# Optimization experiments

Measured on AMD Instinct MI355X. Metric: run time of the kernel, lower is better.

The kernel has to match this reference:

```python
"""Hybrid decoder layer with parallel head groups (Hymba-style integration).

One layer:
  h   = RMSNorm_pre(x)
  p   = h @ W_in                      single combined input projection, columns partitioned:
        [A.q | A.k | A.v | B.c_q | B.c_kv | B.k_rope]
  A   = LongNet-style dilated sliding-window attention (8 heads x 128), partial rotary,
        configs (window, dilation) = (128,1), (512,4), (2048,16), causal, keys gathered by
        stride, the three outputs merged per position/head with weights = softmax denominators
  B   = DeepSeek-V3-style multi-head latent attention (8 heads), low-rank q / kv latents with
        RMSNorm, decoupled shared rotary key, causal, swept over 128-query blocks
  x   = x + RMSNorm_post(concat_heads(A, B) @ W_out)
  x   = x + RMSNorm_post2(W_down relu(RMSNorm_pre2(x) @ W_up)^2)

Inputs: x (BATCH, SEQ, D_MODEL) float32, positions (BATCH, SEQ) int32, per-layer weights
stacked on a leading DEPTH axis. Output: (BATCH, SEQ, D_MODEL).
"""
import jax, jax.numpy as jnp
from jax import lax

D_MODEL = 2048
BATCH = 4
SEQ = 4096
DEPTH = 1

MIX_WIDTH = D_MODEL
HEAD_DIM = 128
DSWA_HEADS = (MIX_WIDTH // 2) // HEAD_DIM
DSWA_CONFIGS = ((128, 1), (512, 4), (2048, 16))
ROT_DIM = HEAD_DIM // 4
ROPE_THETA = 500000.0
MLA_HEADS = (MIX_WIDTH // 2) // HEAD_DIM
Q_LORA_RANK = 512
KV_LORA_RANK = 512
QK_NOPE_DIM = 128
QK_ROPE_DIM = 64
V_HEAD_DIM = 128
D_FF = 4 * D_MODEL
Q_BLOCK = 128
NORM_EPS = 1e-6
NEG_INF = -1e30

A_WIDTH = DSWA_HEADS * HEAD_DIM
IN_SPLITS = (A_WIDTH, 2 * A_WIDTH, 3 * A_WIDTH,
             3 * A_WIDTH + Q_LORA_RANK,
             3 * A_WIDTH + Q_LORA_RANK + KV_LORA_RANK)
IN_COLS = 3 * A_WIDTH + Q_LORA_RANK + KV_LORA_RANK + QK_ROPE_DIM
OUT_ROWS = DSWA_HEADS * HEAD_DIM + MLA_HEADS * V_HEAD_DIM


def _rmsnorm(x, gain):
    xf = x.astype(jnp.float32)
    xf = xf * lax.rsqrt(jnp.mean(xf * xf, axis=-1, keepdims=True) + NORM_EPS)
    return xf.astype(x.dtype) * gain


def _rope(x, positions, rot_dim):
    """Rotate-half rotary on the first rot_dim channels. x (B,S,H,D), positions (B,S)."""
    inv_freq = ROPE_THETA ** (-jnp.arange(0, rot_dim, 2, dtype=jnp.float32) / rot_dim)
    ang = positions.astype(jnp.float32)[..., None] * inv_freq
    cos = jnp.cos(ang)[:, :, None, :]
    sin = jnp.sin(ang)[:, :, None, :]
    xr = x[..., :rot_dim].astype(jnp.float32)
    x1, x2 = xr[..., : rot_dim // 2], xr[..., rot_dim // 2:]
    rot = jnp.concatenate([x1 * cos - x2 * sin, x2 * cos + x1 * sin], axis=-1)
    return jnp.concatenate([rot.astype(x.dtype), x[..., rot_dim:]], axis=-1)


def _dilated_window_attention(q, k, v, window, dilation):
    """Causal dilated sliding window: query t sees t, t-d, t-2d, ..., t-window.
    Keys are gathered by stride (residue classes mod d), then a banded block pattern
    (current + previous 128-block of the strided sequence) is applied.
    q,k,v (B,S,H,D) -> out (B,S,H,D), log-denominator (B,S,H)."""
    B, S, H, D = q.shape
    steps = window // dilation
    span = dilation * Q_BLOCK
    s_pad = -(-S // span) * span
    pad = ((0, 0), (0, s_pad - S), (0, 0), (0, 0))
    q, k, v = jnp.pad(q, pad), jnp.pad(k, pad), jnp.pad(v, pad)
    nb = s_pad // span
    qb = q.reshape(B, nb, Q_BLOCK, dilation, H, D)
    kb = k.reshape(B, nb, Q_BLOCK, dilation, H, D)
    vb = v.reshape(B, nb, Q_BLOCK, dilation, H, D)

    def with_prev(t):
        prev = jnp.pad(t[:, :-1], ((0, 0), (1, 0), (0, 0), (0, 0), (0, 0), (0, 0)))
        return jnp.concatenate([prev, t], axis=2)

    kc, vc = with_prev(kb), with_prev(vb)
    s = jnp.einsum('bniphd,bnjphd->bnphij', qb, kc).astype(jnp.float32) * (D ** -0.5)
    i = jnp.arange(Q_BLOCK)[:, None]
    j = jnp.arange(2 * Q_BLOCK)[None, :]
    dist = i + Q_BLOCK - j
    band = (dist >= 0) & (dist <= steps)
    first = (jnp.arange(nb) == 0)[:, None, None] & (j < Q_BLOCK)[None]
    mask = band[None] & ~first
    s = jnp.where(mask[None, :, None, None], s, NEG_INF)
    m = jnp.max(s, axis=-1, keepdims=True)
    p = jnp.exp(s - m)
    denom = jnp.sum(p, axis=-1, keepdims=True)
    o = jnp.einsum('bnphij,bnjphd->bniphd', (p / denom).astype(v.dtype), vc)
    lse = (m + jnp.log(denom))[..., 0]
    o = o.reshape(B, s_pad, H, D)[:, :S]
    lse = jnp.transpose(lse, (0, 1, 4, 2, 3)).reshape(B, s_pad, H)[:, :S]
    return o, lse


def _causal_block_attention(q, k, v, scale):
    """Dense causal attention swept over 128-query blocks. q,k (B,S,H,Dk), v (B,S,H,Dv)."""
    B, S, H, Dk = q.shape
    nb = S // Q_BLOCK
    qb = q.reshape(B, nb, Q_BLOCK, H, Dk).transpose(1, 0, 2, 3, 4)
    key_pos = jnp.arange(S)

    def one_block(args):
        n, qn = args
        s = jnp.einsum('bqhd,bkhd->bhqk', qn, k).astype(jnp.float32) * scale
        q_pos = n * Q_BLOCK + jnp.arange(Q_BLOCK)
        s = jnp.where((key_pos[None, :] <= q_pos[:, None])[None, None], s, NEG_INF)
        p = jax.nn.softmax(s, axis=-1)
        return jnp.einsum('bhqk,bkhd->bqhd', p.astype(v.dtype), v)

    o = lax.map(one_block, (jnp.arange(nb), qb))
    return o.transpose(1, 0, 2, 3, 4).reshape(B, S, H, v.shape[-1])


def setup_inputs(seed: int = 0) -> dict:
    key = jax.random.key(seed)
    ks = jax.random.split(key, 16)
    f32 = jnp.float32

    def w(k, shape, fan_in):
        return jax.random.normal(k, shape, f32) * (fan_in ** -0.5)

    def gain(k, n):
        return 1.0 + 0.05 * jax.random.normal(k, (DEPTH, n), f32)

    x = jax.random.normal(ks[0], (BATCH, SEQ, D_MODEL), f32)
    offset = jax.random.randint(ks[1], (BATCH, 1), 0, 2048, dtype=jnp.int32)
    positions = offset + jnp.arange(SEQ, dtype=jnp.int32)[None, :]
    return {
        "x": x,
        "positions": positions,
        "norm_attn_pre": gain(ks[2], D_MODEL),
        "norm_attn_post": gain(ks[3], D_MODEL),
        "w_in": w(ks[4], (DEPTH, D_MODEL, IN_COLS), D_MODEL),
        "q_latent_norm": gain(ks[5], Q_LORA_RANK),
        "kv_latent_norm": gain(ks[6], KV_LORA_RANK),
        "w_uq": w(ks[7], (DEPTH, Q_LORA_RANK, MLA_HEADS * (QK_NOPE_DIM + QK_ROPE_DIM)), Q_LORA_RANK),
        "w_ukv": w(ks[8], (DEPTH, KV_LORA_RANK, MLA_HEADS * (QK_NOPE_DIM + V_HEAD_DIM)), KV_LORA_RANK),
        "w_out": w(ks[9], (DEPTH, OUT_ROWS, D_MODEL), OUT_ROWS),
        "norm_mlp_pre": gain(ks[10], D_MODEL),
        "norm_mlp_post": gain(ks[11], D_MODEL),
        "w_up": w(ks[12], (DEPTH, D_MODEL, D_FF), D_MODEL),
        "w_down": w(ks[13], (DEPTH, D_FF, D_MODEL), D_FF),
    }


def reference(x, positions, norm_attn_pre, norm_attn_post, w_in, q_latent_norm,
              kv_latent_norm, w_uq, w_ukv, w_out, norm_mlp_pre, norm_mlp_post,
              w_up, w_down):
    B, S, _ = x.shape
    for layer in range(DEPTH):
        h = _rmsnorm(x, norm_attn_pre[layer])
        proj = h @ w_in[layer]
        a_q, a_k, a_v, c_q, c_kv, k_r = jnp.split(proj, IN_SPLITS, axis=-1)

        a_q = _rope(a_q.reshape(B, S, DSWA_HEADS, HEAD_DIM), positions, ROT_DIM)
        a_k = _rope(a_k.reshape(B, S, DSWA_HEADS, HEAD_DIM), positions, ROT_DIM)
        a_v = a_v.reshape(B, S, DSWA_HEADS, HEAD_DIM)
        outs, lses = [], []
        for window, dilation in DSWA_CONFIGS:
            o, lse = _dilated_window_attention(a_q, a_k, a_v, window, dilation)
            outs.append(o)
            lses.append(lse)
        alpha = jax.nn.softmax(jnp.stack(lses, axis=0), axis=0)
        a_out = jnp.sum(alpha[..., None].astype(a_v.dtype) * jnp.stack(outs, axis=0), axis=0)

        c_q = _rmsnorm(c_q, q_latent_norm[layer])
        q_b = (c_q @ w_uq[layer]).reshape(B, S, MLA_HEADS, QK_NOPE_DIM + QK_ROPE_DIM)
        q_nope, q_rope = q_b[..., :QK_NOPE_DIM], q_b[..., QK_NOPE_DIM:]
        q_rope = _rope(q_rope, positions, QK_ROPE_DIM)
        c_kv = _rmsnorm(c_kv, kv_latent_norm[layer])
        kv = (c_kv @ w_ukv[layer]).reshape(B, S, MLA_HEADS, QK_NOPE_DIM + V_HEAD_DIM)
        k_nope, v_b = kv[..., :QK_NOPE_DIM], kv[..., QK_NOPE_DIM:]
        k_rope = _rope(k_r[:, :, None, :], positions, QK_ROPE_DIM)
        q_full = jnp.concatenate([q_nope, q_rope], axis=-1)
        k_full = jnp.concatenate(
            [k_nope, jnp.broadcast_to(k_rope, (B, S, MLA_HEADS, QK_ROPE_DIM))], axis=-1)
        b_out = _causal_block_attention(q_full, k_full, v_b,
                                        (QK_NOPE_DIM + QK_ROPE_DIM) ** -0.5)

        mixed = jnp.concatenate([a_out.reshape(B, S, DSWA_HEADS * HEAD_DIM),
                                 b_out.reshape(B, S, MLA_HEADS * V_HEAD_DIM)], axis=-1)
        x = x + _rmsnorm(mixed @ w_out[layer], norm_attn_post[layer])

        h = _rmsnorm(x, norm_mlp_pre[layer])
        u = jnp.square(jax.nn.relu(h @ w_up[layer]))
        x = x + _rmsnorm(u @ w_down[layer], norm_mlp_post[layer])
    return x
```

## Files before the change

### kernel.hip

```cpp
#define MK_N_LAUNCHES 1
#define FAST_ATTN_A 1
#define FAST_ATTN_B 1
#include <hip/hip_runtime.h>
#include <hip/hip_cooperative_groups.h>
#include <cstdio>
#include <cstdint>
namespace cg = cooperative_groups;

#ifndef MK_N_LAUNCHES
#define MK_N_LAUNCHES 1
#endif
#ifndef FAST_GEMM
#define FAST_GEMM 1
#endif
#ifndef FAST_ATTN_A
#define FAST_ATTN_A 1
#endif
#ifndef FAST_ATTN_B
#define FAST_ATTN_B 1
#endif

#define LAS __attribute__((address_space(3)))
typedef unsigned short bf16_t;
typedef short bf16x8 __attribute__((ext_vector_type(8)));
typedef short s16x4 __attribute__((ext_vector_type(4)));
typedef float f32x4 __attribute__((ext_vector_type(4)));
typedef float f32x16 __attribute__((ext_vector_type(16)));
typedef unsigned u32x4 __attribute__((ext_vector_type(4)));
typedef unsigned u32x2 __attribute__((ext_vector_type(2)));

constexpr int NB = 4, SEQ = 4096, T = NB * SEQ, DM = 2048, NPROJ = 4352  , FF = 8192, NUP = 3584, LAT = 512;
constexpr float EPS = 1e-6f, LOG2E = 1.4426950408889634f;
constexpr float C2A = 0.08838834764831845f * LOG2E;
constexpr float C2B = 0.07216878364870323f * LOG2E;
constexpr int NTHREADS = 512, NWAVES = 8;
constexpr int LDS_BYTES = 155648;

constexpr size_t MiB = 1u << 20;
constexpr size_t WS_SSQ = 0;
constexpr size_t WS_LSE = 256 * 1024;
constexpr size_t WS_COSA = 2 * MiB, WS_SINA = 3 * MiB;
constexpr size_t WS_COSB = 4 * MiB, WS_SINB = 6 * MiB;
constexpr size_t WS_BTIN = 8 * MiB;
constexpr size_t WS_BTUP = 25 * MiB;
constexpr size_t WS_BTOUT = 29 * MiB;
constexpr size_t WS_BTFU = 37 * MiB;
constexpr size_t WS_BTFD = 69 * MiB;
constexpr size_t WS_HB = 101 * MiB;
constexpr size_t WS_Y = 165 * MiB;
constexpr size_t WS_PROJ = 229 * MiB;
constexpr size_t WS_QB = 365 * MiB;
constexpr size_t WS_KVB = 413 * MiB;
constexpr size_t WS_U = 229 * MiB;
constexpr size_t WS_END = 485 * MiB;

struct Args {
    const float* x; const int* pos; const float* g_pre; const float* g_post; const float* w_in; const float* g_q; const float* g_kv;
    const float* w_uq; const float* w_ukv; const float* w_out; const float* g_pre2; const float* g_post2; const float* w_up; const float* w_down;
    float* out; unsigned char* ws; int ph_lo, ph_hi;
};

__device__ __forceinline__ unsigned cvt_pk_bf16(float lo, float hi) { unsigned r; asm volatile("v_cvt_pk_bf16_f32 %0, %1, %2" : "=v"(r) : "v"(lo), "v"(hi)); return r; }
__device__ __forceinline__ float bf_lo(unsigned w) { return __uint_as_float(w << 16); }
__device__ __forceinline__ float bf_hi(unsigned w) { return __uint_as_float(w & 0xffff0000u); }
__device__ __forceinline__ float bf2f(bf16_t h) { return __uint_as_float((unsigned)h << 16); }
__device__ __forceinline__ float wave_sum(float v) {
#pragma unroll
    for (int o = 1; o < 64; o <<= 1) v += __shfl_xor(v, o);
    return v;
}
__device__ __forceinline__ void store8(bf16_t* p, const float* v) {
    u32x4 w; w.x = cvt_pk_bf16(v[0], v[1]); w.y = cvt_pk_bf16(v[2], v[3]); w.z = cvt_pk_bf16(v[4], v[5]); w.w = cvt_pk_bf16(v[6], v[7]);
    *(u32x4*)p = w;
}
__device__ __forceinline__ void load8f(const bf16_t* p, float* v) {
    const u32x4 w = *(const u32x4*)p;
    v[0] = bf_lo(w.x); v[1] = bf_hi(w.x); v[2] = bf_lo(w.y); v[3] = bf_hi(w.y); v[4] = bf_lo(w.z); v[5] = bf_hi(w.z); v[6] = bf_lo(w.w); v[7] = bf_hi(w.w);
}

struct Ctx {
    bf16_t *PROJ, *QB, *KVB, *Y, *U;
    float* SSQ; const float *COSA, *SINA, *COSB, *SINB;
};
enum { EK_PROJ = 0, EK_UP = 1, EK_OUT = 2, EK_FU = 3 };
__device__ __forceinline__ void rope8(float* v, const float* cs, const float* sn) {
    const f32x4 c = *(const f32x4*)cs, s = *(const f32x4*)sn;
#pragma unroll
    for (int j = 0; j < 4; ++j) { const float a = v[j], b = v[4 + j]; v[j] = a * c[j] - b * s[j]; v[4 + j] = b * c[j] + a * s[j]; }
}
template <int KIND> __device__ __forceinline__ float epi8(const Ctx& C, int row, int col, float* v, float rs_q, float rs_kv) {
    if constexpr (KIND == EK_PROJ) {
        const int pn = col >> 8; float ss = 0.f;
        if (pn < 8) {
            const int c = col & 127;
            if (c < 32) { const int i0 = 4 * (c >> 3); rope8(v, C.COSA + (size_t)row * 16 + i0, C.SINA + (size_t)row * 16 + i0); }
            if (pn < 4) {
#pragma unroll
                for (int j = 0; j < 8; ++j) v[j] *= C2A;
            }
        } else if (pn >= 12 && pn < 16) {
#pragma unroll
            for (int j = 0; j < 8; ++j) ss += v[j] * v[j];
        } else if (pn == 16) {
            const int c = col - 4096;
            if (c < 64) { const int i0 = 16 * (c >> 5) + 4 * ((c & 31) >> 3); rope8(v, C.COSB + (size_t)row * 32 + i0, C.SINB + (size_t)row * 32 + i0); }
        }
        store8(C.PROJ + (size_t)row * NPROJ + col, v);
        return ss;
    } else if constexpr (KIND == EK_UP) {
        if (col < 1536) {
            if (col >= 1024) { const int P = (col - 1024) & 63; const int i0 = 16 * (P >> 5) + 4 * ((P & 31) >> 3); rope8(v, C.COSB + (size_t)row * 32 + i0, C.SINB + (size_t)row * 32 + i0); }
            const float sc = rs_q * C2B;
#pragma unroll
            for (int j = 0; j < 8; ++j) v[j] *= sc;
            store8(C.QB + (size_t)row * 1536 + col, v);
        } else {
#pragma unroll
            for (int j = 0; j < 8; ++j) v[j] *= rs_kv;
            store8(C.KVB + (size_t)row * 2048 + (col - 1536), v);
        }
        return 0.f;
    } else if constexpr (KIND == EK_OUT) {
        store8(C.Y + (size_t)row * DM + col, v); return 0.f;
    } else {
#pragma unroll
        for (int j = 0; j < 8; ++j) { const float r = fmaxf(v[j], 0.f); v[j] = r * r; }
        store8(C.U + (size_t)row * FF + col, v); return 0.f;
    }
}
__device__ __forceinline__ float rs_from_ssq(float ss) { return 1.0f / sqrtf(ss * (1.0f / LAT) + EPS); }

struct GemmDesc { const bf16_t* A; const bf16_t* Bt; int M, N, K, lda; int split_pn; int aoff0, aoff1;
    __device__ __forceinline__ int aoff(int pn) const { return pn < split_pn ? aoff0 : aoff1; } };
template <int KIND> __device__ void naive_gemm(const GemmDesc g, const Ctx& C) {
    const long total = (long)g.M * (g.N / 8);
    for (long idx = (long)blockIdx.x * NTHREADS + threadIdx.x; idx < total; idx += (long)gridDim.x * NTHREADS) {
        const int row = (int)(idx % g.M), col = (int)(idx / g.M) * 8;
        const bf16_t* a = (const bf16_t*)((const char*)g.A + g.aoff(col >> 8)) + (size_t)row * g.lda;
        const bf16_t* b = g.Bt + (size_t)col * g.K;
        float acc[8] = {0.f, 0.f, 0.f, 0.f, 0.f, 0.f, 0.f, 0.f};
        for (int k = 0; k < g.K; k += 8) {
            float av[8]; load8f(a + k, av);
#pragma unroll
            for (int j = 0; j < 8; ++j) { float bv[8]; load8f(b + (size_t)j * g.K + k, bv);
#pragma unroll
                for (int e = 0; e < 8; ++e) acc[j] += av[e] * bv[e]; }
        }
        float rq = 0.f, rkv = 0.f;
        if constexpr (KIND == EK_UP) { rq = rs_from_ssq(C.SSQ[row * 2]); rkv = rs_from_ssq(C.SSQ[row * 2 + 1]); }
        const float ss = epi8<KIND>(C, row, col, acc, rq, rkv);
        if constexpr (KIND == EK_PROJ) { const int pn = col >> 8; if (pn >= 12 && pn < 16) atomicAdd(C.SSQ + row * 2 + (pn >= 14 ? 1 : 0), ss); }
    }
}

namespace pg8 {
#define PG8_LAS __attribute__((address_space(3)))
constexpr int BM = 256, BK = 64, HALF = 128, HTB = HALF * BK * 2  , STAGE_BYTES = 8 * HTB, NXCD = 8, WGM = 8;
__host__ __device__ __forceinline__ int lds_byte(int r, int c) { const int st = (r >> 4) * 2 + (c >> 5), rr = r & 15, cc = c & 31, ob = rr * 64 + cc * 2; return st * 1024 + (ob ^ (((ob >> 9) & 1) << 5)); }
__host__ __device__ __forceinline__ void stage_rc(int b, int& R, int& C) { const int st = b / 1024, sb = b % 1024, swz = sb ^ (((sb >> 9) & 1) << 5); R = (st >> 1) * 16 + swz / 64; C = (st & 1) * 32 + (swz % 64) / 2; }
__host__ __device__ __forceinline__ int perm32(int rho) { const int n = rho >> 4, i = rho & 15; return 8 * (i >> 2) + 4 * n + (i & 3); }
struct Unit { int pm, pn; };
typedef GemmDesc Gemm;
struct StaticOrder {
    int nM, nN, nwg, G, c;
    __host__ __device__ void init(int M, int N, int G_, int c_) { nM = M / BM; nN = N / BM; nwg = nM * nN; G = G_; c = c_; }
    __host__ __device__ bool next(int i, Unit& u) const {
        const long L = (long)i * G + c; if (L >= nwg) return false;
        int wgid = (int)L; { const int q = nwg / NXCD, r = nwg % NXCD, xcd = wgid % NXCD, off = wgid / NXCD; wgid = (xcd < r ? xcd * (q + 1) : r * (q + 1) + (xcd - r) * q) + off; }
        const int nig = WGM * nN, gid = wgid / nig, fm = gid * WGM, gsz = (nM - fm) < WGM ? (nM - fm) : WGM;
        u.pm = fm + ((wgid % nig) % gsz); u.pn = (wgid % nig) / gsz; return true;
    }
    __device__ __forceinline__ void a_ready(const Unit&) const {}
    __device__ __forceinline__ void done(const Unit&) const {}
};
template <int KIND> struct EpiK {
    static constexpr bool PERM = true, AFTER_DRAIN = false;
    Ctx C;
    __device__ __forceinline__ void operator()(const f32x4 (&acc)[2][2][4][2], const Unit& u, int wr, int wc, int fr, int fq) const {
#pragma unroll
        for (int ai = 0; ai < 2; ++ai)
#pragma unroll
            for (int m = 0; m < 4; ++m) {
                const int row = u.pm * BM + ai * HALF + wr * 64 + m * 16 + fr;
                float rq = 0.f, rkv = 0.f, ssum = 0.f;
                if constexpr (KIND == EK_UP) { if (u.pn < 6) rq = rs_from_ssq(C.SSQ[row * 2]); else rkv = rs_from_ssq(C.SSQ[row * 2 + 1]); }
#pragma unroll
                for (int bj = 0; bj < 2; ++bj) {
                    const int col = u.pn * BM + bj * HALF + wc * 32 + fq * 8;
                    float v[8] = {acc[ai][bj][m][0][0], acc[ai][bj][m][0][1], acc[ai][bj][m][0][2], acc[ai][bj][m][0][3], acc[ai][bj][m][1][0], acc[ai][bj][m][1][1], acc[ai][bj][m][1][2], acc[ai][bj][m][1][3]};
                    ssum += epi8<KIND>(C, row, col, v, rq, rkv);
                }
                if constexpr (KIND == EK_PROJ) {
// ... 326 lines not shown
}
struct Blk {
    const bf16_t* Qn; const bf16_t* Qr; int ldq, ldqr;
    const bf16_t* Kn; const bf16_t* Kr; int ldk, ldkr;
    const bf16_t* V;
    bf16_t* O; int ldo;
    float* LSE; int ldl;
    int P0, W, skv;
};
template <int DK, bool SK>
__device__ __forceinline__ void attn_block(const Blk& B, LAS char* lds) {
    constexpr int RS = DK * 2, SHM_K = KVBLK * RS;
    const int tid = threadIdx.x, wid = __builtin_amdgcn_readfirstlane(tid >> 6), lane = tid & 63, r32 = lane & 31, hi = lane >> 5;
    const int W = B.W;
    const int lowk = B.P0 - W + 1; const int j_lo = lowk > 0 ? lowk / KVBLK : 0;
    int j_hi = (B.P0 + QB - 1) / KVBLK + 1; if (j_hi > B.skv / KVBLK) j_hi = B.skv / KVBLK;
    const int NT = j_hi - j_lo;
    const int qlo = B.P0 + wid * QBLK, qm = qlo + r32 - 4 * hi;
    LAS char* V_lds = lds; LAS char* K_lds = lds + 2 * SHM_V;
    LAS float* wsf = (LAS float*)(lds + 2 * SHM_V + 2 * SHM_K) + wid * 64; LAS float* li_l = wsf; LAS float* al_l = wsf + 32;
    float m_reg = -1e30f, l_reg = 0; f32x16 o[4] = {};
    const int sr = tid >> 4, sc = (tid & 15) * 8, vst0 = v_st(sr, sc), vst1 = v_st(32 + sr, sc), kws = sr * RS + ((sc * 2) ^ ((sr & 7) << 4));
    const int rr_ = tid >> 3, rc_ = (tid & 7) * 8, krs = rr_ * RS + ((256 + rc_ * 2) ^ ((rr_ & 7) << 4));
    const int vb0 = (int)(uintptr_t)V_lds + v_rd_base(lane);
    const unsigned offKV = (unsigned)(sr * B.ldk + sc) * 2u, offKr = (unsigned)(rr_ * B.ldkr + rc_) * 2u;
    LAS char* qrope = lds + 2 * SHM_V + 2 * SHM_K + 2048 + wid * 8192 + lane * 16;
    bf16x8 st_v0, st_v1, st_k0, st_k1, st_k2;
#define KBASE(t) ((j_lo + (t)) * KVBLK)
#define GLD(base, uoff) (*(const bf16x8*)((const char*)(base) + (uoff)))
#define SLOAD(t) do { const size_t kbo_ = (size_t)KBASE(t) * (size_t)B.ldk * 2; const char* vb_ = (const char*)B.V + kbo_; const char* kb_ = (const char*)B.Kn + kbo_; \
        st_v0 = GLD(vb_, offKV); st_v1 = GLD(vb_ + (size_t)B.ldk * 64, offKV); st_k0 = GLD(kb_, offKV); st_k1 = GLD(kb_ + (size_t)B.ldk * 64, offKV); \
        if constexpr (DK == 192) st_k2 = GLD((const char*)B.Kr + (size_t)KBASE(t) * (size_t)B.ldkr * 2, offKr); } while (0)
#define SWRITE_K(bf) do { *(LAS bf16x8*)(K_lds + (bf) * SHM_K + kws) = st_k0; *(LAS bf16x8*)(K_lds + (bf) * SHM_K + kws + 32 * RS) = st_k1; \
        if constexpr (DK == 192) *(LAS bf16x8*)(K_lds + (bf) * SHM_K + krs) = st_k2; } while (0)
#define SWRITE_V(bf) do { *(LAS bf16x8*)(V_lds + (bf) * SHM_V + vst0) = st_v0; *(LAS bf16x8*)(V_lds + (bf) * SHM_V + vst1) = st_v1; } while (0)
#define VMW() asm volatile("s_waitcnt vmcnt(0)" ::: "memory")
#define RESC(a) do { if (__any((a) < 1.f)) { if (hi == 0) al_l[r32] = (a); asm volatile("s_waitcnt lgkmcnt(0)" ::: "memory");              \
                     _Pragma("unroll") for (int d_ = 0; d_ < 4; ++d_) _Pragma("unroll") for (int r = 0; r < 16; ++r) o[d_][r] *= al_l[crow(r, hi)]; } } while (0)
#define ACT(t) (KBASE(t) <= qlo + QBLK - 1 && KBASE(t) + KVBLK - 1 >= qlo - W + 1)
#define MASKT(P0_, P1_, t) do { const int kb_ = KBASE(t); if ((!SK || ACT(t)) && (kb_ + KVBLK - 1 > qlo || kb_ <= qlo + QBLK - 1 - W)) mask_tile(P0_, P1_, qm - kb_, (unsigned)W); } while (0)
    SLOAD(0);
    bf16x8 qr[DK == 192 ? 4 : 8];
#pragma unroll
    for (int d0 = 0; d0 < (DK == 192 ? 4 : 8); ++d0) qr[d0] = *(const bf16x8*)(B.Qn + (size_t)(wid * QBLK + r32) * B.ldq + d0 * 16 + hi * 8);
    if constexpr (DK == 192) {
#pragma unroll
        for (int d0 = 4; d0 < 8; ++d0) *(LAS bf16x8*)(qrope + (d0 - 4) * 1024) = *(const bf16x8*)(B.Qn + (size_t)(wid * QBLK + r32) * B.ldq + d0 * 16 + hi * 8);
#pragma unroll
        for (int d0 = 0; d0 < 4; ++d0) *(LAS bf16x8*)(qrope + (4 + d0) * 1024) = *(const bf16x8*)(B.Qr + (size_t)(wid * QBLK + r32) * B.ldqr + d0 * 16 + hi * 8);
    }
    VMW(); SWRITE_K(0); SWRITE_V(0);
    if (NT > 1) SLOAD(1);
    __syncthreads();
    f32x16 pA0, pA1, pB0, pB1; float mnA, mnB, alA, alB; bf16x8 pa0, pa1, pa2, pa3;
    SBAR(); qkt<DK, 0, SK>(pA0, pA1, K_lds, r32, hi, qr, qrope, ACT(0));
    MASKT(pA0, pA1, 0); partialSM(pA0, pA1, m_reg, mnA, alA);
    if (NT > 1) { VMW(); SWRITE_K(1); SWRITE_V(1); }
    __syncthreads();
#define HALF_STEP(PX0, PX1, mnX, alX, PY0, PY1, alY, t, KB, VB, SB) do {                                                      \
        SBAR(); qkt<DK, KB, SK>(PX0, PX1, K_lds, r32, hi, qr, qrope, ACT(t));                                                        \
        finishSM(PY0, PY1, alY, l_reg, pa0, pa1, pa2, pa3); SBAR();                                                           \
        if ((t) + 1 < NT) { SLOAD((t) + 1); SBAR(); }                                                                         \
        pv_tile<VB, SK>(o, vb0, pa0, pa1, pa2, pa3, ACT((t) - 1)); MASKT(PX0, PX1, (t)); partialSM(PX0, PX1, m_reg, mnX, alX); \
        __syncthreads();                                                                                                      \
        if ((t) + 1 < NT) { VMW(); SWRITE_K(SB); SWRITE_V(SB); }                                                              \
        RESC(alX); __syncthreads(); } while (0)
    for (int t = 1; t + 1 < NT; t += 2) {
        HALF_STEP(pB0, pB1, mnB, alB, pA0, pA1, alA, t, 1, 0, 0);
        HALF_STEP(pA0, pA1, mnA, alA, pB0, pB1, alB, t + 1, 0, 1, 1);
    }
    const bool even = (NT & 1) == 0;
    if (even) { SBAR(); qkt<DK, 1, SK>(pB0, pB1, K_lds, r32, hi, qr, qrope, ACT(NT - 1)); SBAR(); }
    finishSM(pA0, pA1, alA, l_reg, pa0, pa1, pa2, pa3); SBAR();
    pv_tile<0, SK>(o, vb0, pa0, pa1, pa2, pa3, ACT(even ? NT - 2 : NT - 1));
    if (even) { MASKT(pB0, pB1, NT - 1); partialSM(pB0, pB1, m_reg, mnB, alB); RESC(alB);
        finishSM(pB0, pB1, alB, l_reg, pa0, pa1, pa2, pa3); SBAR(); pv_tile<1, SK>(o, vb0, pa0, pa1, pa2, pa3, ACT(NT - 1)); }
    if (hi == 0) { li_l[r32] = l_reg; if (B.LSE) B.LSE[(size_t)(wid * QBLK + r32) * B.ldl] = m_reg + __builtin_amdgcn_logf(l_reg); }
    asm volatile("s_waitcnt lgkmcnt(0)" ::: "memory");
    float rli[16];
#pragma unroll
    for (int r = 0; r < 16; ++r) rli[r] = __builtin_amdgcn_rcpf(li_l[crow(r, hi)]);
    const char* Owb = (const char*)(B.O + (size_t)(wid * QBLK) * B.ldo);
    const unsigned ooff = (unsigned)(4 * hi * B.ldo + r32) * 2u;
#pragma unroll
    for (int r = 0; r < 16; ++r) { const char* rowp = Owb + (size_t)((r & 3) + 8 * (r >> 2)) * (size_t)B.ldo * 2;
#pragma unroll
        for (int d0 = 0; d0 < 4; ++d0) { const float v = o[d0][r] * rli[r]; const float vn = __shfl_xor(v, 1);
            if ((r32 & 1) == 0) *(unsigned*)(rowp + ooff + d0 * 64) = cvtpk(v, vn); } }
    __syncthreads();
#undef KBASE
#undef SLOAD
#undef GLD
#undef SWRITE_K
#undef SWRITE_V
#undef VMW
#undef RESC
#undef ACT
#undef MASKT
#undef HALF_STEP
}
#undef SBAR
}

__device__ __forceinline__ void fast_attn_a(const Args& a, LAS char* lds) {
    const bf16_t* PROJ = (const bf16_t*)(a.ws + WS_PROJ);
    float* LSE = (float*)(a.ws + WS_LSE);
    for (int it = blockIdx.x; it < 32 * 48; it += gridDim.x) {
        const int bh = it / 48, x = it % 48, b = bh >> 3, hh = bh & 7;
        int c, d, r, qb, slen;
        if (x < 16) { c = 0; d = 1; r = 0; qb = x; slen = 4096; } else if (x < 32) { c = 1; d = 4; r = (x - 16) >> 2; qb = (x - 16) & 3; slen = 1024; } else { c = 2; d = 16; r = x - 32; qb = 0; slen = 256; }
        const long row0 = (long)b * SEQ + r;
        att::Blk B;
        B.ldq = d * NPROJ; B.ldk = B.ldq; B.ldqr = 0; B.ldkr = 0; B.Qr = nullptr; B.Kr = nullptr;
        B.P0 = qb * 256; B.W = 129; B.skv = slen;
        B.Qn = PROJ + (row0 + (long)B.P0 * d) * NPROJ + hh * 128;
        B.Kn = PROJ + row0 * NPROJ + 1024 + hh * 128; B.V = PROJ + row0 * NPROJ + 2048 + hh * 128;
        if (c == 0) { B.O = (bf16_t*)(a.ws + WS_HB) + (row0 + (long)B.P0 * d) * DM + hh * 128; B.ldo = d * DM; }
        else { B.O = (bf16_t*)(a.ws + WS_Y + (size_t)(c - 1) * 32 * MiB) + (row0 + (long)B.P0 * d) * 1024 + hh * 128; B.ldo = d * 1024; }
        B.LSE = LSE + (size_t)c * T * 8 + (row0 + (long)B.P0 * d) * 8 + hh; B.ldl = d * 8;
        att::attn_block<128, true>(B, lds);
    }
}
__device__ __forceinline__ void merge_a(const Args& a) {
    const float* LSE = (const float*)(a.ws + WS_LSE); bf16_t* MIX = (bf16_t*)(a.ws + WS_HB);
    const bf16_t* O1 = (const bf16_t*)(a.ws + WS_Y); const bf16_t* O2 = (const bf16_t*)(a.ws + WS_Y + 32 * MiB);
    const long total = (long)T * 128;
    for (long idx = (long)blockIdx.x * NTHREADS + threadIdx.x; idx < total; idx += (long)gridDim.x * NTHREADS) {
        const long t = idx >> 7; const int cg8 = (int)(idx & 127), hh = cg8 >> 4;
        const float l0 = LSE[t * 8 + hh], l1 = LSE[(size_t)T * 8 + t * 8 + hh], l2 = LSE[(size_t)2 * T * 8 + t * 8 + hh];
        const float mx = fmaxf(l0, fmaxf(l1, l2)); float w0 = exp2f(l0 - mx), w1 = exp2f(l1 - mx), w2 = exp2f(l2 - mx); const float inv = 1.0f / (w0 + w1 + w2); w0 *= inv; w1 *= inv; w2 *= inv;
        float v0[8], v1[8], v2[8]; load8f(MIX + t * DM + cg8 * 8, v0); load8f(O1 + t * 1024 + cg8 * 8, v1); load8f(O2 + t * 1024 + cg8 * 8, v2);
#pragma unroll
        for (int j = 0; j < 8; ++j) v0[j] = w0 * v0[j] + w1 * v1[j] + w2 * v2[j];
        store8(MIX + t * DM + cg8 * 8, v0);
    }
}
__device__ __forceinline__ void fast_attn_b(const Args& a, LAS char* lds) {
    const bf16_t* PROJ = (const bf16_t*)(a.ws + WS_PROJ); const bf16_t* QB = (const bf16_t*)(a.ws + WS_QB); const bf16_t* KVB = (const bf16_t*)(a.ws + WS_KVB); bf16_t* MIX = (bf16_t*)(a.ws + WS_HB);
    for (int it = blockIdx.x; it < 256; it += gridDim.x) {
        const int bh = it >> 3, s8 = it & 7, b = bh >> 3, hh = bh & 7;
        for (int pass = 0; pass < 2; ++pass) {
            const int qb = pass ? 15 - s8 : s8; const long row0 = (long)b * SEQ;
            att::Blk B;
            B.P0 = qb * 256; B.W = 1 << 30; B.skv = SEQ;
            B.Qn = QB + (row0 + B.P0) * 1536 + hh * 128; B.ldq = 1536; B.Qr = QB + (row0 + B.P0) * 1536 + 1024 + hh * 64; B.ldqr = 1536;
            B.Kn = KVB + row0 * 2048 + hh * 256; B.ldk = 2048; B.Kr = PROJ + row0 * NPROJ + 4096; B.ldkr = NPROJ;
            B.V = KVB + row0 * 2048 + hh * 256 + 128;
            B.O = MIX + (row0 + B.P0) * DM + 1024 + hh * 128; B.ldo = DM; B.LSE = nullptr; B.ldl = 0;
            att::attn_block<192, false>(B, lds);
        }
    }
}

__global__ void __launch_bounds__(NTHREADS) hybrid_fwd(Args args) {
    extern __shared__ __attribute__((aligned(16))) unsigned char lds_raw[];
    LAS unsigned char* lds = (LAS unsigned char*)lds_raw;
    cg::grid_group grid = cg::this_grid();
    unsigned char* ws = args.ws;
    Ctx C; C.PROJ = (bf16_t*)(ws + WS_PROJ); C.QB = (bf16_t*)(ws + WS_QB); C.KVB = (bf16_t*)(ws + WS_KVB); C.Y = (bf16_t*)(ws + WS_Y); C.U = (bf16_t*)(ws + WS_U);
    C.SSQ = (float*)(ws + WS_SSQ); C.COSA = (const float*)(ws + WS_COSA); C.SINA = (const float*)(ws + WS_SINA); C.COSB = (const float*)(ws + WS_COSB); C.SINB = (const float*)(ws + WS_SINB);
    const int lo = args.ph_lo, hi = args.ph_hi;
#define IN(k) (lo <= (k) && (k) < hi)
#define SEAM(k) do { if (IN(k) && IN((k) + 1)) grid.sync(); } while (0)
#if FAST_GEMM
#define RUN_GEMM(KIND, g) do { pg8::StaticOrder S_; S_.init((g).M, (g).N, (int)gridDim.x, (int)blockIdx.x); pg8::EpiK<KIND> E_{C}; \
        pg8::gemm_phase<pg8::EpiK<KIND>, pg8::StaticOrder, true, true>(lds, (g), S_, E_); __syncthreads(); } while (0)
#else
#define RUN_GEMM(KIND, g) naive_gemm<KIND>((g), C)
#endif
    if (IN(0)) { p0_prologue(args, lds); }
    SEAM(0);
    if (IN(1)) { const GemmDesc g{(const bf16_t*)(ws + WS_HB), (const bf16_t*)(ws + WS_BTIN), T, NPROJ, DM, DM, 0, 0, 0}; RUN_GEMM(EK_PROJ, g); }
    SEAM(1);
    if (IN(2)) { const GemmDesc g{(const bf16_t*)(ws + WS_PROJ), (const bf16_t*)(ws + WS_BTUP), T, NUP, LAT, NPROJ, 6, 3072 * 2, 3584 * 2}; RUN_GEMM(EK_UP, g);
#if FAST_ATTN_A
        fast_attn_a(args, (LAS char*)lds);
#else
        naive_attn_a(args);
#endif
    }
    SEAM(2);
    if (IN(3)) {
#if FAST_ATTN_A
        merge_a(args);
#endif
#if FAST_ATTN_B
        fast_attn_b(args, (LAS char*)lds);
#else
        naive_attn_b(args);
#endif
    }
    SEAM(3);
    if (IN(4)) { const GemmDesc g{(const bf16_t*)(ws + WS_HB), (const bf16_t*)(ws + WS_BTOUT), T, DM, DM, DM, 0, 0, 0}; RUN_GEMM(EK_OUT, g); }
    SEAM(4);
    if (IN(5)) { row_pass1(args); }
    SEAM(5);
    if (IN(6)) { const GemmDesc g{(const bf16_t*)(ws + WS_HB), (const bf16_t*)(ws + WS_BTFU), T, FF, DM, DM, 0, 0, 0}; RUN_GEMM(EK_FU, g); }
    SEAM(6);
    if (IN(7)) { const GemmDesc g{(const bf16_t*)(ws + WS_U), (const bf16_t*)(ws + WS_BTFD), T, DM, FF, FF, 0, 0, 0}; RUN_GEMM(EK_OUT, g); }
    SEAM(7);
    if (IN(8)) { row_pass2(args); }
}

extern "C" void kernel_launch(void* const* d_in, const int* in_sizes, int n_in, void* d_out, int out_size, void* d_ws, size_t ws_size, hipStream_t stream) {
    static int grid = 0;
    if (grid == 0) {
        if (n_in != 14 || in_sizes[0] != T * DM || out_size != T * DM || ws_size < WS_END) { fprintf(stderr, "kernel_launch: unexpected shapes / workspace (n_in %d, ws %zu, need %zu)\n", n_in, ws_size, (size_t)WS_END); grid = -1; return; }
        int dev = 0, cus = 0, per_cu = 0;
        (void)hipGetDevice(&dev); (void)hipDeviceGetAttribute(&cus, hipDeviceAttributeMultiprocessorCount, dev);
        if (hipFuncSetAttribute((const void*)hybrid_fwd, hipFuncAttributeMaxDynamicSharedMemorySize, LDS_BYTES) != hipSuccess) { fprintf(stderr, "kernel_launch: hipFuncSetAttribute failed\n"); grid = -1; return; }
        if (hipOccupancyMaxActiveBlocksPerMultiprocessor(&per_cu, (const void*)hybrid_fwd, NTHREADS, LDS_BYTES) != hipSuccess || per_cu < 1) { fprintf(stderr, "kernel_launch: occupancy query failed (%d)\n", per_cu); (void)hipGetLastError(); per_cu = 1; }
        grid = cus * (per_cu > 1 ? 1 : per_cu);
        if (grid <= 0) grid = 256;
    }
    if (grid < 0) return;
    Args a{};
    a.x = (const float*)d_in[0]; a.pos = (const int*)d_in[1]; a.g_pre = (const float*)d_in[2]; a.g_post = (const float*)d_in[3]; a.w_in = (const float*)d_in[4];
    a.g_q = (const float*)d_in[5]; a.g_kv = (const float*)d_in[6]; a.w_uq = (const float*)d_in[7]; a.w_ukv = (const float*)d_in[8]; a.w_out = (const float*)d_in[9];
    a.g_pre2 = (const float*)d_in[10]; a.g_post2 = (const float*)d_in[11]; a.w_up = (const float*)d_in[12]; a.w_down = (const float*)d_in[13];
    a.out = (float*)d_out; a.ws = (unsigned char*)d_ws;
    constexpr int NPH = 9;
    for (int li = 0; li < MK_N_LAUNCHES; ++li) {
        a.ph_lo = (MK_N_LAUNCHES == 1) ? 0 : li; a.ph_hi = (MK_N_LAUNCHES == 1) ? NPH : li + 1;
        void* kargs[] = {&a};
        const hipError_t e = hipLaunchCooperativeKernel((const void*)hybrid_fwd, dim3(grid), dim3(NTHREADS), kargs, LDS_BYTES, stream);
        if (e != hipSuccess) { fprintf(stderr, "kernel_launch: cooperative launch %d failed: %s (grid %d)\n", li, hipGetErrorString(e), grid); break; }
    }
}
```

Measured before the change: 2.079 ms.

## Replace cooperative grid.sync with hierarchical per-XCD atomic barrier

```diff
diff --git a/kernel.hip b/kernel.hip
--- a/kernel.hip
+++ b/kernel.hip
@@ -1,6 +1,4 @@
 #define MK_N_LAUNCHES 1
-#define FAST_ATTN_A 1
-#define FAST_ATTN_B 1
 #include <hip/hip_runtime.h>
 #include <hip/hip_cooperative_groups.h>
 #include <cstdio>
@@ -34,10 +32,11 @@
 constexpr float C2A = 0.08838834764831845f * LOG2E;
 constexpr float C2B = 0.07216878364870323f * LOG2E;
 constexpr int NTHREADS = 512, NWAVES = 8;
-constexpr int LDS_BYTES = 155648;
+constexpr int LDS_BYTES = 155648, MISC_OFF = LDS_BYTES - 64;
 
 constexpr size_t MiB = 1u << 20;
 constexpr size_t WS_SSQ = 0;
+constexpr size_t WS_BAR = 128 * 1024;
 constexpr size_t WS_LSE = 256 * 1024;
 constexpr size_t WS_COSA = 2 * MiB, WS_SINA = 3 * MiB;
 constexpr size_t WS_COSB = 4 * MiB, WS_SINB = 6 * MiB;
@@ -670,52 +669,162 @@
     }
 }
 
+#define RLX_AGENT __ATOMIC_RELAXED, __HIP_MEMORY_SCOPE_AGENT
+#define XB_TMO      128
+#define XB_XCNT(j)  (256  + 64 * (j))
+#define XB_XSUB(j)  (1280 + 64 * (j))
+#define XB_XGEN(j)  (2304 + 64 * (j))
+#define XB_TOP      3328
+#define XB_TOPGEN   3392
+#define XCD_BAR_WORDS 3456
+#define XB_SPIN_CAP (1u << 18)
+
+__device__ __forceinline__ unsigned xb_ld(unsigned* p)              { return __hip_atomic_load(p, __ATOMIC_RELAXED, __HIP_MEMORY_SCOPE_AGENT); }
+__device__ __forceinline__ unsigned xb_add(unsigned* p, unsigned v) { return __hip_atomic_fetch_add(p, v, __ATOMIC_RELAXED, __HIP_MEMORY_SCOPE_AGENT); }
+__device__ __forceinline__ unsigned xb_xcc_id() { return (unsigned)__builtin_amdgcn_s_getreg((3 << 11) | 20) & 0xFu; }
+#define XB_SPIN(cond, bar) do { unsigned _sp = 0; while (cond) { __builtin_amdgcn_s_sleep(1); \
+    if ((++_sp & 255u) == 0u) { if (xb_ld(&(bar)[XB_TMO])) break; if (_sp > XB_SPIN_CAP) { atomicAdd(&(bar)[XB_TMO], 1u); break; } } } } while (0)
+
+struct XcdBarrier {
+    unsigned* bar; unsigned x;
+    volatile LAS unsigned* st;
+};
+
+__device__ __forceinline__ XcdBarrier xcd_barrier_post(unsigned* bar, volatile LAS unsigned* st) {
+    XcdBarrier b; b.bar = bar; b.x = xb_xcc_id(); b.st = st;
+    if (threadIdx.x == 0) (void)xb_add(&bar[XB_XCNT(b.x)], 1u);
+    return b;
+}
+__device__ __forceinline__ void xcd_barrier_complete(unsigned* bar, unsigned x, unsigned& nloc, unsigned& nx) {
+    const unsigned G = gridDim.x * gridDim.y * gridDim.z;
+    unsigned sum, cnt, mine, sp = 0u;
+    for (;;) {
+        sum = 0u; cnt = 0u; mine = 0u;
+#pragma unroll
+        for (unsigned j = 0; j < 16; ++j) { const unsigned c = xb_ld(&bar[XB_XCNT(j)]); sum += c; cnt += (c > 0u) ? 1u : 0u; mine = (j == x) ? c : mine; }
+        if (sum == G) break;
+        __builtin_amdgcn_s_sleep(1);
+        if ((++sp & 255u) == 0u) { if (xb_ld(&bar[XB_TMO])) break; if (sp > XB_SPIN_CAP) { atomicAdd(&bar[XB_TMO], 1u); break; } }
+    }
+    nloc = mine > 0u ? mine : 1u; nx = cnt > 0u ? cnt : 1u;
+}
+
+__device__ __forceinline__ void xcd_barrier(const XcdBarrier& b) {
+    asm volatile("s_waitcnt vmcnt(0)" ::: "memory");
+    __syncthreads();
+    if (threadIdx.x == 0) {
+        unsigned* bar = b.bar;
+        __builtin_amdgcn_s_waitcnt(0);
+        unsigned nloc = b.st[0], nx = b.st[1];
+        if (nloc == 0u) { xcd_barrier_complete(bar, b.x, nloc, nx); b.st[0] = nloc; b.st[1] = nx; }
+        const unsigned old = xb_add(&bar[XB_XSUB(b.x)], 1u);
+        const unsigned gen = old / nloc;
+        if (old + 1u == (gen + 1u) * nloc) {
+            __builtin_amdgcn_fence(__ATOMIC_RELEASE, "agent");
+            asm volatile("s_waitcnt vmcnt(0)" ::: "memory");
+            const unsigned og = xb_add(&bar[XB_TOP], 1u);
+            const unsigned tg = og / nx;
+            if (og + 1u == (tg + 1u) * nx) xb_add(&bar[XB_TOPGEN], 1u);
+            else XB_SPIN(xb_ld(&bar[XB_TOPGEN]) == tg, bar);
+            __builtin_amdgcn_fence(__ATOMIC_ACQUIRE, "agent");
+            xb_add(&bar[XB_XGEN(b.x)], 1u);
+            asm volatile("s_waitcnt vmcnt(0)" ::: "memory");
+        } else {
+            XB_SPIN(xb_ld(&bar[XB_XGEN(b.x)]) == gen, bar);
+            __builtin_amdgcn_fence(__ATOMIC_ACQUIRE, "agent");
+            asm volatile("s_waitcnt vmcnt(0)" ::: "memory");
+        }
+    }
+    __syncthreads();
+}
+
 __global__ void __launch_bounds__(NTHREADS) hybrid_fwd(Args args) {
     extern __shared__ __attribute__((aligned(16))) unsigned char lds_raw[];
     LAS unsigned char* lds = (LAS unsigned char*)lds_raw;
     cg::grid_group grid = cg::this_grid();
     unsigned char* ws = args.ws;
+    volatile LAS unsigned* MISC = (volatile LAS unsigned*)(lds + MISC_OFF);
+    if (threadIdx.x < 16) MISC[threadIdx.x] = 0u;
+    __syncthreads();
+    XcdBarrier bar = xcd_barrier_post((unsigned*)(ws + WS_BAR), MISC + 8);
+    if (args.ph_hi > 1000) grid.sync();
     Ctx C; C.PROJ = (bf16_t*)(ws + WS_PROJ); C.QB = (bf16_t*)(ws + WS_QB); C.KVB = (bf16_t*)(ws + WS_KVB); C.Y = (bf16_t*)(ws + WS_Y); C.U = (bf16_t*)(ws + WS_U);
     C.SSQ = (float*)(ws + WS_SSQ); C.COSA = (const float*)(ws + WS_COSA); C.SINA = (const float*)(ws + WS_SINA); C.COSB = (const float*)(ws + WS_COSB); C.SINB = (const float*)(ws + WS_SINB);
     const int lo = args.ph_lo, hi = args.ph_hi;
 #define IN(k) (lo <= (k) && (k) < hi)
-#define SEAM(k) do { if (IN(k) && IN((k) + 1)) grid.sync(); } while (0)
+#define SEAM(k) do { if (IN(k) && IN((k) + 1)) xcd_barrier(bar); } while (0)
+#define GSYNC() xcd_barrier(bar)
 #if FAST_GEMM
 #define RUN_GEMM(KIND, g) do { pg8::StaticOrder S_; S_.init((g).M, (g).N, (int)gridDim.x, (int)blockIdx.x); pg8::EpiK<KIND> E_{C}; \
         pg8::gemm_phase<pg8::EpiK<KIND>, pg8::StaticOrder, true, true>(lds, (g), S_, E_); __syncthreads(); } while (0)
 #else
 #define RUN_GEMM(KIND, g) naive_gemm<KIND>((g), C)
 #endif
-    if (IN(0)) { p0_prologue(args, lds); }
+#ifndef PROBE_MASK
+#define PROBE_MASK 0
+#endif
+#define PH0() do { if (IN(0)) { p0_prologue(args, lds); } } while (0)
+#define PH1() do { if (IN(1)) { const GemmDesc g{(const bf16_t*)(ws + WS_HB), (const bf16_t*)(ws + WS_BTIN), T, NPROJ, DM, DM, 0, 0, 0}; RUN_GEMM(EK_PROJ, g); } } while (0)
+#if FAST_ATTN_A
+#define PH2A() fast_attn_a(args, (LAS char*)lds)
+#define PH3A() merge_a(args)
+#else
+#define PH2A() naive_attn_a(args)
+#define PH3A() do {} while (0)
+#endif
+#if FAST_ATTN_B
+#define PH3B() fast_attn_b(args, (LAS char*)lds)
+#else
+#define PH3B() naive_attn_b(args)
+#endif
+#define PH2() do { if (IN(2)) { const GemmDesc g{(const bf16_t*)(ws + WS_PROJ), (const bf16_t*)(ws + WS_BTUP), T, NUP, LAT, NPROJ, 6, 3072 * 2, 3584 * 2}; RUN_GEMM(EK_UP, g); PH2A(); } } while (0)
+#define PH3() do { if (IN(3)) { PH3A(); PH3B(); } } while (0)
+#define PH4() do { if (IN(4)) { const GemmDesc g{(const bf16_t*)(ws + WS_HB), (const bf16_t*)(ws + WS_BTOUT), T, DM, DM, DM, 0, 0, 0}; RUN_GEMM(EK_OUT, g); } } while (0)
+#define PH5() do { if (IN(5)) { row_pass1(args); } } while (0)
+#define PH6() do { if (IN(6)) { const GemmDesc g{(const bf16_t*)(ws + WS_HB), (const bf16_t*)(ws + WS_BTFU), T, FF, DM, DM, 0, 0, 0}; RUN_GEMM(EK_FU, g); } } while (0)
+#define PH7() do { if (IN(7)) { const GemmDesc g{(const bf16_t*)(ws + WS_U), (const bf16_t*)(ws + WS_BTFD), T, DM, FF, FF, 0, 0, 0}; RUN_GEMM(EK_OUT, g); } } while (0)
+    PH0();
+#if (PROBE_MASK >> 0) & 1
+    GSYNC(); PH0();
+#endif
     SEAM(0);
-    if (IN(1)) { const GemmDesc g{(const bf16_t*)(ws + WS_HB), (const bf16_t*)(ws + WS_BTIN), T, NPROJ, DM, DM, 0, 0, 0}; RUN_GEMM(EK_PROJ, g); }
+    PH1();
     SEAM(1);
-    if (IN(2)) { const GemmDesc g{(const bf16_t*)(ws + WS_PROJ), (const bf16_t*)(ws + WS_BTUP), T, NUP, LAT, NPROJ, 6, 3072 * 2, 3584 * 2}; RUN_GEMM(EK_UP, g);
-#if FAST_ATTN_A
-        fast_attn_a(args, (LAS char*)lds);
-#else
-        naive_attn_a(args);
-#endif
-    }
+    PH2();
     SEAM(2);
-    if (IN(3)) {
-#if FAST_ATTN_A
-        merge_a(args);
-#endif
-#if FAST_ATTN_B
-        fast_attn_b(args, (LAS char*)lds);
-#else
-        naive_attn_b(args);
-#endif
-    }
+    PH3();
+#if (PROBE_MASK >> 2) & 1
+    GSYNC(); PH2(); GSYNC(); PH3();
+#endif
+#if (PROBE_MASK >> 8) & 1
+    GSYNC(); PH2A(); GSYNC(); PH3A();
+#endif
+#if (PROBE_MASK >> 9) & 1
+    GSYNC(); PH3B();
+#endif
+#if (PROBE_MASK >> 10) & 1
+    for (int i_ = 0; i_ < 20; ++i_) GSYNC();
+#endif
     SEAM(3);
-    if (IN(4)) { const GemmDesc g{(const bf16_t*)(ws + WS_HB), (const bf16_t*)(ws + WS_BTOUT), T, DM, DM, DM, 0, 0, 0}; RUN_GEMM(EK_OUT, g); }
+    PH4();
+#if (PROBE_MASK >> 4) & 1
+    GSYNC(); PH4();
+#endif
     SEAM(4);
-    if (IN(5)) { row_pass1(args); }
+    PH5();
+#if (PROBE_MASK >> 5) & 1
+    GSYNC(); PH5();
+#endif
     SEAM(5);
-    if (IN(6)) { const GemmDesc g{(const bf16_t*)(ws + WS_HB), (const bf16_t*)(ws + WS_BTFU), T, FF, DM, DM, 0, 0, 0}; RUN_GEMM(EK_FU, g); }
+    PH6();
+#if (PROBE_MASK >> 6) & 1
+    GSYNC(); PH6();
+#endif
     SEAM(6);
-    if (IN(7)) { const GemmDesc g{(const bf16_t*)(ws + WS_U), (const bf16_t*)(ws + WS_BTFD), T, DM, FF, FF, 0, 0, 0}; RUN_GEMM(EK_OUT, g); }
+    PH7();
+#if (PROBE_MASK >> 7) & 1
+    GSYNC(); PH7();
+#endif
     SEAM(7);
     if (IN(8)) { row_pass2(args); }
 }
@@ -737,6 +846,7 @@
     a.g_q = (const float*)d_in[5]; a.g_kv = (const float*)d_in[6]; a.w_uq = (const float*)d_in[7]; a.w_ukv = (const float*)d_in[8]; a.w_out = (const float*)d_in[9];
     a.g_pre2 = (const float*)d_in[10]; a.g_post2 = (const float*)d_in[11]; a.w_up = (const float*)d_in[12]; a.w_down = (const float*)d_in[13];
     a.out = (float*)d_out; a.ws = (unsigned char*)d_ws;
+    if (hipMemsetAsync((char*)d_ws + WS_BAR, 0, XCD_BAR_WORDS * 4, stream) != hipSuccess) { fprintf(stderr, "kernel_launch: memset of the barrier words failed\n"); return; }
     constexpr int NPH = 9;
     for (int li = 0; li < MK_N_LAUNCHES; ++li) {
         a.ph_lo = (MK_N_LAUNCHES == 1) ? 0 : li; a.ph_hi = (MK_N_LAUNCHES == 1) ? NPH : li + 1;
```

Result: faster. 1.926 ms (-7.4%).
